# Kernel tuning notes

Measured on AMD Instinct MI355X. Metric: run time of the kernel, lower is better.

The kernel has to match this reference:

```python
import math
import jax, jax.numpy as jnp
from jax import lax

D_MODEL = 1024
BATCH = 2
SEQ = 8192
DEPTH = 1
DEC_BATCH = 8
DEC_SEQ = 4096

HEAD_DIM = 64
SSD_HEADS = 8
SSD_WIDTH = SSD_HEADS * HEAD_DIM
SSD_GROUPS = 2
SSD_STATE = 128
SSD_CONV = 5
SSD_CHUNK = 128
ATT_HEADS = 8
ATT_WIDTH = ATT_HEADS * HEAD_DIM
MIX_WIDTH = SSD_WIDTH + ATT_WIDTH
DILATED_PATTERNS = ((128, 1), (512, 4), (2048, 16))
ROPE_DIMS = HEAD_DIM // 4
ROPE_THETA = 500000.0
MEM_LEN = 256
XATT_HEADS = 4
XATT_HEAD_DIM = D_MODEL // XATT_HEADS
D_FF = 4 * D_MODEL
EPS = 1e-6
NEG_INF = -1e30
CONV_CH = SSD_WIDTH + 2 * SSD_GROUPS * SSD_STATE
OFF_Z = 0
OFF_XBC = OFF_Z + SSD_WIDTH
OFF_DT = OFF_XBC + CONV_CH
OFF_Q = OFF_DT + 2 * SSD_HEADS
OFF_K = OFF_Q + ATT_WIDTH
OFF_V = OFF_K + ATT_WIDTH
IN_COLS = OFF_V + ATT_WIDTH


def rmsnorm(x, g):
    xf = x.astype(jnp.float32)
    y = xf * lax.rsqrt(jnp.mean(xf * xf, axis=-1, keepdims=True) + EPS)
    return (y * g.astype(jnp.float32)).astype(x.dtype)


def rope_partial(t, pos):
    half = ROPE_DIMS // 2
    inv_freq = jnp.power(jnp.float32(ROPE_THETA), -jnp.arange(half, dtype=jnp.float32) / half)
    ang = pos.astype(jnp.float32)[:, None] * inv_freq[None, :]
    cos = jnp.cos(ang)[:, None, :]
    sin = jnp.sin(ang)[:, None, :]
    t1 = t[..., :half]
    t2 = t[..., half:ROPE_DIMS]
    return jnp.concatenate([t1 * cos - t2 * sin, t2 * cos + t1 * sin, t[..., ROPE_DIMS:]], axis=-1)


def centred_depthwise_conv(u, w, b):
    pad = (SSD_CONV - 1) // 2
    out = lax.conv_general_dilated(u, w[:, None, :].astype(u.dtype), window_strides=(1,),
                                   padding=[(pad, pad)], dimension_numbers=('NWC', 'WIO', 'NWC'),
                                   feature_group_count=u.shape[-1])
    return out + b.astype(u.dtype)


def ssd_chunked_scan(x, dt, A, Bm, Cm):
    bsz, l, h, p = x.shape
    g, n = Bm.shape[2], Bm.shape[3]
    r = h // g
    q = SSD_CHUNK
    c = l // q
    x = x.reshape(bsz, c, q, g, r, p)
    dt = dt.reshape(bsz, c, q, g, r)
    Bm = Bm.reshape(bsz, c, q, g, n)
    Cm = Cm.reshape(bsz, c, q, g, n)
    a_cs = jnp.cumsum(dt * A.reshape(g, r), axis=2)
    xdt = x * dt[..., None]
    causal = jnp.tril(jnp.ones((q, q), dtype=bool))[:, :, None, None]
    seg = a_cs[:, :, :, None] - a_cs[:, :, None, :]
    lmat = jnp.where(causal, jnp.exp(jnp.where(causal, seg, 0.0)), 0.0)
    cb = jnp.einsum('bcign,bcjgn->bcijg', Cm, Bm)
    y_diag = jnp.einsum('bcijg,bcijgr,bcjgrp->bcigrp', cb, lmat, xdt)
    decay_to_end = jnp.exp(a_cs[:, :, -1:] - a_cs)
    chunk_states = jnp.einsum('bcjgn,bcjgr,bcjgrp->bcgrpn', Bm, decay_to_end, xdt)
    chunk_decay = jnp.exp(a_cs[:, :, -1])

    def step(carry, inp):
        st, dec = inp
        return carry * dec[..., None, None] + st, carry

    init = jnp.zeros((bsz, g, r, p, n), jnp.float32)
    _, prev = lax.scan(step, init, (jnp.moveaxis(chunk_states, 1, 0), jnp.moveaxis(chunk_decay, 1, 0)))
    prev = jnp.moveaxis(prev, 0, 1)
    y_off = jnp.einsum('bcign,bcgrpn,bcigr->bcigrp', Cm, prev, jnp.exp(a_cs))
    return (y_diag + y_off).reshape(bsz, l, h, p)


def ssd_mixer(u_z, u_xbc, u_dt, conv_w, conv_b, A_log, dt_bias, D, norm_g):
    bsz, s, _ = u_z.shape
    xbc = jax.nn.silu(centred_depthwise_conv(u_xbc, conv_w, conv_b)).astype(jnp.float32)
    xs = xbc[..., :SSD_WIDTH].reshape(bsz, s, SSD_HEADS, HEAD_DIM)
    nbc = SSD_GROUPS * SSD_STATE
    Bm = xbc[..., SSD_WIDTH:SSD_WIDTH + nbc].reshape(bsz, s, SSD_GROUPS, SSD_STATE)
    Cm = xbc[..., SSD_WIDTH + nbc:].reshape(bsz, s, SSD_GROUPS, SSD_STATE)
    dt = jax.nn.softplus(u_dt.astype(jnp.float32).reshape(bsz, s, 2, SSD_HEADS) + dt_bias.astype(jnp.float32))
    A = -jnp.exp(A_log.astype(jnp.float32))
    flip = lambda t: jnp.flip(t, axis=1)
    y_fwd = ssd_chunked_scan(xs, dt[:, :, 0], A[0], Bm, Cm)
    y_bwd = flip(ssd_chunked_scan(flip(xs), flip(dt[:, :, 1]), A[1], flip(Bm), flip(Cm)))
    y = (y_fwd + y_bwd + D.astype(jnp.float32)[:, None] * xs).reshape(bsz, s, SSD_WIDTH)
    y = y * jax.nn.silu(u_z.astype(jnp.float32))
    return rmsnorm(y, norm_g)


def band_pattern(q, k, v, dil, half):
    bsz, s, h, e = q.shape
    L = s // dil
    blk = half
    nb = -(-L // blk)
    Lp = nb * blk

    def to_classes(t, lo, hi):
        t = t.reshape(bsz, L, dil, h, e).transpose(0, 2, 1, 3, 4)
        return jnp.pad(t, ((0, 0), (0, 0), (lo, hi), (0, 0), (0, 0)))

    def windows(t):
        tr = to_classes(t, blk, Lp - L + blk).reshape(bsz, dil, nb + 2, blk, h, e)
        return jnp.concatenate([tr[:, :, :-2], tr[:, :, 1:-1], tr[:, :, 2:]], axis=3)

    qc = to_classes(q, 0, Lp - L).reshape(bsz, dil, nb, blk, h, e)
    kw = windows(k)
    vw = windows(v)
    ii = jnp.arange(blk)[:, None]
    tt = jnp.arange(3 * blk)[None, :]
    delta = tt - blk - ii
    m_k = jnp.arange(nb)[:, None, None] * blk - blk + tt[None]
    valid = (jnp.abs(delta) <= half)[None] & (m_k >= 0) & (m_k < L)
    scores = jnp.einsum('bdnihe,bdnthe->bdnhit', qc, kw) / math.sqrt(e)
    scores = jnp.where(valid[:, None], scores, NEG_INF)
    mx = jnp.max(scores, axis=-1, keepdims=True)
    pr = jnp.exp(scores - mx)
    den = jnp.sum(pr, axis=-1)
    o = jnp.einsum('bdnhit,bdnthe->bdnihe', pr, vw) / jnp.moveaxis(den, 3, 4)[..., None]
    lse = jnp.moveaxis(mx[..., 0] + jnp.log(den), 3, 4)

    def from_classes(t):
        tail = t.shape[4:]
        t = t.reshape(bsz, dil, Lp, *tail)[:, :, :L]
        return jnp.swapaxes(t, 1, 2).reshape(bsz, s, *tail)

    return from_classes(o), from_classes(lse)


def dilated_attention(q, k, v):
    outs = []
    lses = []
    for window, dil in DILATED_PATTERNS:
        o, lse = band_pattern(q, k, v, dil, window // (2 * dil))
        outs.append(o)
        lses.append(lse)
    w = jax.nn.softmax(jnp.stack(lses, axis=0), axis=0)
    return jnp.sum(w[..., None] * jnp.stack(outs, axis=0), axis=0)


def attention_mixer(u_q, u_k, u_v, q_g, k_g, out_g):
    bsz, s, _ = u_q.shape
    pos = jnp.arange(s)
    shp = (bsz, s, ATT_HEADS, HEAD_DIM)
    q = rope_partial(rmsnorm(u_q.reshape(shp).astype(jnp.float32), q_g), pos)
    k = rope_partial(rmsnorm(u_k.reshape(shp).astype(jnp.float32), k_g), pos)
    v = u_v.reshape(shp).astype(jnp.float32)
    o = dilated_attention(q, k, v).reshape(bsz, s, ATT_WIDTH)
    return rmsnorm(o, out_g)


def memory_cross_attention(hn, memn, wq, wkv, q_g, k_g, wo):
    bsz, s, _ = hn.shape
    m = memn.shape[1]
    q = (hn @ wq).reshape(bsz, s, XATT_HEADS, XATT_HEAD_DIM).astype(jnp.float32)
    kv = (memn @ wkv).reshape(bsz, m, 2, XATT_HEADS, XATT_HEAD_DIM).astype(jnp.float32)
    q = rmsnorm(q, q_g)
    k = rmsnorm(kv[:, :, 0], k_g)
    v = kv[:, :, 1]
    sc = jnp.einsum('bshe,bmhe->bhsm', q, k) / math.sqrt(XATT_HEAD_DIM)
    p = jax.nn.softmax(sc, axis=-1)
    o = jnp.einsum('bhsm,bmhe->bshe', p, v).reshape(bsz, s, D_MODEL)
    return o.astype(hn.dtype) @ wo


def encoder_layer(x, mem, p):
    u = rmsnorm(x, p['mix_norm_g']) @ p['w_in']
    ssd_out = ssd_mixer(u[..., OFF_Z:OFF_XBC], u[..., OFF_XBC:OFF_DT], u[..., OFF_DT:OFF_Q],
                        p['conv_w'], p['conv_b'], p['ssd_A_log'], p['ssd_dt_bias'], p['ssd_D'],
                        p['ssd_norm_g'])
    att_out = attention_mixer(u[..., OFF_Q:OFF_K], u[..., OFF_K:OFF_V], u[..., OFF_V:IN_COLS],
                              p['att_q_norm_g'], p['att_k_norm_g'], p['att_out_norm_g'])
    h = x + jnp.concatenate([ssd_out, att_out], axis=-1).astype(x.dtype) @ p['w_out']
    h = h + memory_cross_attention(rmsnorm(h, p['xatt_norm_g']), rmsnorm(mem, p['mem_norm_g']),
                                   p['xatt_wq'], p['xatt_wkv'], p['xatt_q_norm_g'],
                                   p['xatt_k_norm_g'], p['xatt_wo'])
    hm = rmsnorm(h, p['mlp_norm_g'])
    return h + jnp.square(jax.nn.relu(hm @ p['mlp_w1'])) @ p['mlp_w2']


def trunk(x, mem, params):
    for layer in range(DEPTH):
        x = encoder_layer(x, mem, {name: arr[layer] for name, arr in params.items()})
    return x


def setup_inputs(seed: int = 0) -> dict:
    key = jax.random.key(seed)
    ks = jax.random.split(key, 32)
    f32 = jnp.float32
    nrm = lambda k, shape, scale: jax.random.normal(k, shape, f32) * scale
    gain = lambda k, n: 1.0 + 0.02 * jax.random.normal(k, (DEPTH, n), f32)
    dt0 = jnp.exp(jax.random.uniform(ks[8], (DEPTH, 2, SSD_HEADS), f32, math.log(1e-3), math.log(1e-1)))
    return {
        'x_prompt': nrm(ks[0], (BATCH, SEQ, D_MODEL), 1.0),
        'x_sample': nrm(ks[1], (DEC_BATCH, DEC_SEQ, D_MODEL), 1.0),
        'mem_prompt': nrm(ks[2], (BATCH, MEM_LEN, D_MODEL), 1.0),
        'mem_sample': nrm(ks[3], (DEC_BATCH, MEM_LEN, D_MODEL), 1.0),
        'mix_norm_g': gain(ks[4], D_MODEL),
        'w_in': nrm(ks[5], (DEPTH, D_MODEL, IN_COLS), D_MODEL ** -0.5),
        'conv_w': nrm(ks[6], (DEPTH, SSD_CONV, CONV_CH), SSD_CONV ** -0.5),
        'conv_b': nrm(ks[7], (DEPTH, CONV_CH), 0.02),
        'ssd_A_log': jnp.log(jax.random.uniform(ks[9], (DEPTH, 2, SSD_HEADS), f32, 1.0, 16.0)),
        'ssd_dt_bias': dt0 + jnp.log(-jnp.expm1(-dt0)),
        'ssd_D': 1.0 + 0.02 * jax.random.normal(ks[10], (DEPTH, SSD_HEADS), f32),
        'ssd_norm_g': gain(ks[11], SSD_WIDTH),
        'att_q_norm_g': gain(ks[12], HEAD_DIM),
        'att_k_norm_g': gain(ks[13], HEAD_DIM),
        'att_out_norm_g': gain(ks[14], ATT_WIDTH),
        'w_out': nrm(ks[15], (DEPTH, MIX_WIDTH, D_MODEL), MIX_WIDTH ** -0.5),
        'xatt_norm_g': gain(ks[16], D_MODEL),
        'mem_norm_g': gain(ks[17], D_MODEL),
        'xatt_wq': nrm(ks[18], (DEPTH, D_MODEL, D_MODEL), D_MODEL ** -0.5),
        'xatt_wkv': nrm(ks[19], (DEPTH, D_MODEL, 2 * D_MODEL), D_MODEL ** -0.5),
        'xatt_q_norm_g': gain(ks[20], XATT_HEAD_DIM),
        'xatt_k_norm_g': gain(ks[21], XATT_HEAD_DIM),
        'xatt_wo': nrm(ks[22], (DEPTH, D_MODEL, D_MODEL), D_MODEL ** -0.5),
        'mlp_norm_g': gain(ks[23], D_MODEL),
        'mlp_w1': nrm(ks[24], (DEPTH, D_MODEL, D_FF), D_MODEL ** -0.5),
        'mlp_w2': nrm(ks[25], (DEPTH, D_FF, D_MODEL), D_FF ** -0.5),
    }


# ... rest of the reference not shown
```

## Files before the change

### kernel.hip

```cpp
#include <hip/hip_runtime.h>
#include <hip/hip_cooperative_groups.h>
#include <cstdio>
#include <cstdint>
namespace cg = cooperative_groups;
namespace pg8 {
#define PG8_LAS __attribute__((address_space(3)))
typedef unsigned short bf16_t;
typedef short bf16x8 __attribute__((ext_vector_type(8)));
typedef float f32x4 __attribute__((ext_vector_type(4)));
typedef unsigned u32x4 __attribute__((ext_vector_type(4)));
constexpr int BM = 256, BK = 64, HALF = 128, HTB = HALF * BK * 2  , STAGE_BYTES = 8 * HTB, NXCD = 8, WGM = 8;

__host__ __device__ __forceinline__ int lds_byte(int r, int c) { const int st = (r >> 4) * 2 + (c >> 5), rr = r & 15, cc = c & 31, ob = rr * 64 + cc * 2; return st * 1024 + (ob ^ (((ob >> 9) & 1) << 5)); }
__host__ __device__ __forceinline__ void stage_rc(int b, int& R, int& C) { const int st = b / 1024, sb = b % 1024, swz = sb ^ (((sb >> 9) & 1) << 5); R = (st >> 1) * 16 + swz / 64; C = (st & 1) * 32 + (swz % 64) / 2; }
__host__ __device__ __forceinline__ int perm32(int rho) { const int n = rho >> 4, i = rho & 15; return 8 * (i >> 2) + 4 * n + (i & 3); }

struct Unit { int pm, pn; };
struct Gemm { const bf16_t* A; const bf16_t* Bt; int M, N, K; };

struct StaticOrder {
    int nM, nN, nwg, G, c;
    __host__ __device__ void init(int M, int N, int G_, int c_) { nM = M / BM; nN = N / BM; nwg = nM * nN; G = G_; c = c_; }
    __host__ __device__ bool next(int i, Unit& u) const {
        const long L = (long)i * G + c; if (L >= nwg) return false;
// ... 104 lines not shown
#pragma unroll
            for (int b = 0; b < 2; ++b)
#pragma unroll
                for (int m = 0; m < 4; ++m)
#pragma unroll
                    for (int n = 0; n < 2; ++n) acc[a][b][m][n] = (f32x4){0.f, 0.f, 0.f, 0.f};
        cur = nxt; cA = nA; cB = nB; ++ui;
        if constexpr (ALIGN_EPI) { if (wr == 1) PG8_BAR; }
    }
    PG8_WAIT_V(0);
    if constexpr (!ALIGN_EPI) { if (wr == 0) PG8_BAR; }
    PG8_BAR;
    if constexpr (Epi::AFTER_DRAIN) { E.fused(acc, cur, wr, wc, fr, fq, lds, wid, lane); S.done(cur); }
#undef PG8_SA
#undef PG8_SB
#undef PG8_STAGE
#undef PG8_LDA
#undef PG8_LDB
#undef PG8_MMA
#undef PG8_WAIT_V
#undef PG8_WAIT_L
#undef PG8_BAR
#undef PG8_SCHED
}
}
namespace pg8 {
constexpr int TPROMPT = 16384;
template <int MODE> struct EpiG {
    static constexpr bool PERM = true, AFTER_DRAIN = false;
    bf16_t* ob; int ldb; float* of; const float* r0; const float* r1; float* ssq; const float* rin; size_t split_stride; float* dt; const bf16_t* rb;
    __device__ __forceinline__ void operator()(const f32x4 (&acc)[2][2][4][2], const Unit& u, int wr, int wc, int fr, int fq) const {
        const int row0 = u.pm * BM + wr * 64 + fr; const int colt = u.pn * BM; const int cl = wc * 32 + 8 * fq;
        if (MODE == 2 || MODE == 5 || MODE == 7) {
            f32x4 ra[8][2][2]; u32x4 rv[8][2];
            constexpr int AHEAD = (MODE == 2) ? 1 : 2;
#define EPI_LDRES(g_) do { const int nrow_ = row0 + ((g_) >> 2) * HALF + ((g_) & 3) * 16; \
                if (MODE == 2) { const float* rp_ = (nrow_ < TPROMPT ? r0 + (size_t)nrow_ * 1024 : r1 + (size_t)(nrow_ - TPROMPT) * 1024) + colt + cl; \
                    _Pragma("unroll") for (int bj = 0; bj < 2; ++bj) { ra[g_][bj][0] = *(const f32x4*)(rp_ + bj * HALF); ra[g_][bj][1] = *(const f32x4*)(rp_ + bj * HALF + 4); } } \
                else { const bf16_t* rp_ = rb + (size_t)nrow_ * 1024 + colt + cl; \
                    _Pragma("unroll") for (int bj = 0; bj < 2; ++bj) rv[g_][bj] = *(const u32x4*)(rp_ + bj * HALF); } } while (0)
#pragma unroll
            for (int g = 0; g < AHEAD; ++g) EPI_LDRES(g);
#pragma unroll
            for (int g = 0; g < 8; ++g) {
                const int ai = g >> 2, m = g & 3; const int row = row0 + ai * HALF + m * 16;
                if (g + AHEAD < 8) EPI_LDRES(g + AHEAD);
                float s = 0.f;
#pragma unroll
                for (int bj = 0; bj < 2; ++bj) {
                    f32x4 v0 = acc[ai][bj][m][0], v1 = acc[ai][bj][m][1];
                    if (MODE == 2) { v0 += ra[g][bj][0]; v1 += ra[g][bj][1]; }
                    else { const u32x4 rr = rv[g][bj];
                        v0[0] += __uint_as_float(rr.x << 16); v0[1] += __uint_as_float(rr.x & 0xffff0000u); v0[2] += __uint_as_float(rr.y << 16); v0[3] += __uint_as_float(rr.y & 0xffff0000u);
                        v1[0] += __uint_as_float(rr.z << 16); v1[1] += __uint_as_float(rr.z & 0xffff0000u); v1[2] += __uint_as_float(rr.w << 16); v1[3] += __uint_as_float(rr.w & 0xffff0000u); }
                    if (MODE == 7) { float* op = of + (size_t)row * 1024 + colt + cl + bj * HALF; *(f32x4*)op = v0; *(f32x4*)(op + 4) = v1; }
                    else { u32x4 w; w.x = cvt_pk_bf16(v0[0], v0[1]); w.y = cvt_pk_bf16(v0[2], v0[3]); w.z = cvt_pk_bf16(v1[0], v1[1]); w.w = cvt_pk_bf16(v1[2], v1[3]);
                        *(u32x4*)(ob + (size_t)row * 1024 + colt + cl + bj * HALF) = w;
                        s += (v0[0] * v0[0] + v0[1] * v0[1]) + (v0[2] * v0[2] + v0[3] * v0[3]) + (v1[0] * v1[0] + v1[1] * v1[1]) + (v1[2] * v1[2] + v1[3] * v1[3]); }
                }
                if (MODE != 7) { s += __shfl_xor(s, 16); s += __shfl_xor(s, 32); if (fq == 0) unsafeAtomicAdd(ssq + row, s); }
            }
#undef EPI_LDRES
            return;
        }
        float rsv[2][4];
        if (MODE == 3 || MODE == 6) {
#pragma unroll
            for (int ai = 0; ai < 2; ++ai)
#pragma unroll
                for (int m = 0; m < 4; ++m) rsv[ai][m] = rin[row0 + ai * HALF + m * 16];
#pragma unroll
            for (int ai = 0; ai < 2; ++ai)
#pragma unroll
                for (int m = 0; m < 4; ++m) rsv[ai][m] = 1.0f / sqrtf(rsv[ai][m] * (1.0f / 1024.0f) + 1e-6f);
        }
#pragma unroll
        for (int ai = 0; ai < 2; ++ai)
#pragma unroll
            for (int m = 0; m < 4; ++m) {
                const int row = row0 + ai * HALF + m * 16;
                if (MODE == 0) {
#pragma unroll
                    for (int bj = 0; bj < 2; ++bj) { const f32x4 v0 = acc[ai][bj][m][0], v1 = acc[ai][bj][m][1]; u32x4 w; w.x = cvt_pk_bf16(v0[0], v0[1]); w.y = cvt_pk_bf16(v0[2], v0[3]); w.z = cvt_pk_bf16(v1[0], v1[1]); w.w = cvt_pk_bf16(v1[2], v1[3]);
                        *(u32x4*)(ob + (size_t)row * ldb + colt + cl + bj * HALF) = w; }
                } else if (MODE == 1) {
                    if (u.pn < 12) { bf16_t* base = ob + (size_t)(u.pn >> 1) * split_stride + (size_t)row * 512 + (u.pn & 1) * 256 + cl;
#pragma unroll
// ... 20 lines not shown
                            s += (v0[0] * v0[0] + v0[1] * v0[1]) + (v0[2] * v0[2] + v0[3] * v0[3]) + (v1[0] * v1[0] + v1[1] * v1[1]) + (v1[2] * v1[2] + v1[3] * v1[3]); }
                        else { float* op = of + (size_t)row * 1024 + colt + cl + bj * HALF; *(f32x4*)op = v0; *(f32x4*)(op + 4) = v1; } }
                    if (MODE == 5) { s += __shfl_xor(s, 16); s += __shfl_xor(s, 32); if (fq == 0) unsafeAtomicAdd(ssq + row, s); }
                } else if (MODE == 3 || MODE == 6) {
                    const float rs = rsv[ai][m]; float s = 0.f;
#pragma unroll
                    for (int bj = 0; bj < 2; ++bj) { f32x4 v0 = acc[ai][bj][m][0] * rs, v1 = acc[ai][bj][m][1] * rs;
                        if (MODE == 6) {
#pragma unroll
                            for (int e = 0; e < 4; ++e) { const float a = fmaxf(v0[e], 0.f), b = fmaxf(v1[e], 0.f); v0[e] = a * a; v1[e] = b * b; } }
                        u32x4 w; w.x = cvt_pk_bf16(v0[0], v0[1]); w.y = cvt_pk_bf16(v0[2], v0[3]); w.z = cvt_pk_bf16(v1[0], v1[1]); w.w = cvt_pk_bf16(v1[2], v1[3]);
                        *(u32x4*)(ob + (size_t)row * ldb + colt + cl + bj * HALF) = w;
                        if (MODE == 3) s += (v0[0] * v0[0] + v0[1] * v0[1]) + (v0[2] * v0[2] + v0[3] * v0[3]) + (v1[0] * v1[0] + v1[1] * v1[1]) + (v1[2] * v1[2] + v1[3] * v1[3]); }
                    if (MODE == 3) { s += __shfl_xor(s, 16); s += __shfl_xor(s, 32); if (fq == 0) unsafeAtomicAdd(ssq + (size_t)row * 4 + u.pn, s); }
                }
            }
    }
};
}
#define LAS __attribute__((address_space(3)))
typedef unsigned short bf16;
typedef unsigned v4u __attribute__((ext_vector_type(4)));
typedef unsigned v2u __attribute__((ext_vector_type(2)));
typedef float f32x4 __attribute__((ext_vector_type(4)));
typedef short bf16x8 __attribute__((ext_vector_type(8)));
typedef short v4i16_t __attribute__((ext_vector_type(4)));

constexpr int T = 49152, TP = 16384, DM = 1024, NMEM = 2560;
constexpr size_t MiB = 1u << 20;
constexpr size_t SLOT = (size_t)T * 512 * 2;
constexpr size_t OFF_WIN = 384 * MiB, OFF_MEMN = 392 * MiB, OFF_KX = 400 * MiB, OFF_VXT = 408 * MiB, OFF_DT = 416 * MiB, OFF_DEC = 420 * MiB;
constexpr size_t OFF_HB2 = 384 * MiB;
constexpr size_t OFF_W1 = 480 * MiB, OFF_W2 = 488 * MiB, OFF_WOUT = 496 * MiB, OFF_WQ = 498 * MiB, OFF_WKV = 500 * MiB, OFF_WO = 504 * MiB, OFF_SSQ = 506 * MiB;
constexpr size_t OFF_BAR = 509 * MiB;
constexpr size_t WS_NEED = 512 * MiB;
constexpr int LDS_BYTES = 147456;
constexpr float EPS = 1e-6f;
constexpr float LOG2E = 1.4426950408889634f;

struct Args { const float* in[26]; float* out; unsigned char* ws; int ph_lo, ph_hi, flags, pad; };

typedef float f32x2_t __attribute__((ext_vector_type(2))); typedef __bf16 bf16x2_t __attribute__((ext_vector_type(2)));
__device__ __forceinline__ unsigned pk2(float lo, float hi) { const f32x2_t v = {lo, hi}; const bf16x2_t b = __builtin_convertvector(v, bf16x2_t); return __builtin_bit_cast(unsigned, b); }
__device__ __forceinline__ unsigned f2bf(float f) { return pk2(f, 0.f) & 0xffffu; }
__device__ __forceinline__ float bflo(unsigned u) { return __uint_as_float(u << 16); }
__device__ __forceinline__ float bfhi(unsigned u) { return __uint_as_float(u & 0xffff0000u); }
__device__ __forceinline__ float bf1(bf16 b) { return __uint_as_float((unsigned)b << 16); }
__device__ __forceinline__ float wave_sum(float v) {
#pragma unroll
    for (int o = 1; o < 64; o <<= 1) v += __shfl_xor(v, o);
    return v; }
__device__ __forceinline__ float wave_max(float v) {
#pragma unroll
    for (int o = 1; o < 64; o <<= 1) v = fmaxf(v, __shfl_xor(v, o));
    return v; }
__device__ __forceinline__ void seq_of(int t, int& start, int& len) { if (t < TP) { start = t & ~8191; len = 8192; } else { start = TP + ((t - TP) & ~4095); len = 4096; } }
#define LDSW() asm volatile("s_waitcnt lgkmcnt(0)" ::: "memory")
#define MFMA16(a, b, c) __builtin_amdgcn_mfma_f32_16x16x32_bf16((a), (b), (c), 0, 0, 0)
__device__ __forceinline__ bf16x8 tr_frag(LAS unsigned char* img, int stride, int rowA, int rowB, int col0, int lane) {
    const int q = (lane & 15) >> 2, pp = lane & 3;
    const v4i16_t a = __builtin_amdgcn_ds_read_tr16_b64_v4i16((LAS v4i16_t*)(img + (rowA + q) * stride + (col0 + 4 * pp) * 2));
    const v4i16_t b = __builtin_amdgcn_ds_read_tr16_b64_v4i16((LAS v4i16_t*)(img + (rowB + q) * stride + (col0 + 4 * pp) * 2));
    return (bf16x8){a[0], a[1], a[2], a[3], b[0], b[1], b[2], b[3]};
}
__device__ __forceinline__ bf16x8 pack8(const f32x4& a, const f32x4& b) { v4u w; w.x = pk2(a[0], a[1]); w.y = pk2(a[2], a[3]); w.z = pk2(b[0], b[1]); w.w = pk2(b[2], b[3]); return __builtin_bit_cast(bf16x8, w); }

__device__ __forceinline__ void p0_transpose_item(const float* W, int ldw, int K, int ncols, bf16* WT, int row_off, const float* g0, const float* g1, LAS float* scr, int item, int lane) {
    const int nblk = ncols / 32, kb = item / nblk, nb = item % nblk, k0 = 64 * kb, n0 = 32 * nb;
#pragma unroll
    for (int i = 0; i < 8; ++i) { const int kk = 8 * i + (lane >> 3), nq = (lane & 7) * 4; const int k = k0 + kk; const float gg = g0 ? (k < 512 ? g0[k] : g1[k - 512]) : 1.0f;
        const f32x4 v = *(const f32x4*)(W + (size_t)k * ldw + n0 + nq);
        scr[kk * 33 + nq] = v[0] * gg; scr[kk * 33 + nq + 1] = v[1] * gg; scr[kk * 33 + nq + 2] = v[2] * gg; scr[kk * 33 + nq + 3] = v[3] * gg; }
    LDSW();
    const int c = lane & 7;
#pragma unroll
    for (int j = 0; j < 4; ++j) { const int n = (lane >> 3) + 8 * j; const LAS float* s = scr + (8 * c) * 33 + n;
        v4u o; o.x = pk2(s[0 * 33], s[1 * 33]); o.y = pk2(s[2 * 33], s[3 * 33]); o.z = pk2(s[4 * 33], s[5 * 33]); o.w = pk2(s[6 * 33], s[7 * 33]);
        *(v4u*)(WT + (size_t)(row_off + n0 + n) * K + k0 + 8 * c) = o; }
    LDSW();
}
template <int NR> __device__ __forceinline__ void rms_rows_to_bf16(const float* const (&xrow)[NR], const f32x4 (&g)[4], bf16* const (&orow)[NR], int lane) {
    f32x4 v[NR][4];
#pragma unroll
    for (int r = 0; r < NR; ++r)
#pragma unroll
        for (int j = 0; j < 4; ++j) v[r][j] = ((const f32x4*)xrow[r])[lane + 64 * j];
#pragma unroll
    for (int r = 0; r < NR; ++r) { float s = 0.f;
#pragma unroll
        for (int j = 0; j < 4; ++j) s += (v[r][j].x * v[r][j].x + v[r][j].y * v[r][j].y) + (v[r][j].z * v[r][j].z + v[r][j].w * v[r][j].w);
        const float rs = 1.0f / sqrtf(wave_sum(s) * (1.0f / 1024.0f) + EPS);
        unsigned long long* o8 = (unsigned long long*)orow[r] + lane;
#pragma unroll
        for (int j = 0; j < 4; ++j) o8[64 * j] = (unsigned long long)pk2(v[r][j].x * rs * g[j].x, v[r][j].y * rs * g[j].y) | ((unsigned long long)pk2(v[r][j].z * rs * g[j].z, v[r][j].w * rs * g[j].w) << 32); }
}
__device__ __forceinline__ void phase_prologue(const Args& A, LAS unsigned char* lds, int tid, int lane, int wave) {
    unsigned char* ws = A.ws;
    LAS float* scr = (LAS float*)(lds + wave * 16384);
    const int G = gridDim.x, gw = blockIdx.x * 8 + wave, NGW = G * 8;
    bf16* Win_t = (bf16*)(ws + OFF_WIN);
    for (int it = gw; it < 8192; it += NGW) {
        int r = it;
        if (r < 768) { p0_transpose_item(A.in[5], 3088, 1024, 1536, Win_t, 0, nullptr, nullptr, scr, r, lane); continue; } r -= 768;
        if (r < 768) { p0_transpose_item(A.in[5] + 1552, 3088, 1024, 1536, Win_t, 1536, nullptr, nullptr, scr, r, lane); continue; } r -= 768;
        if (r < 512) { p0_transpose_item(A.in[15], 1024, 1024, 1024, (bf16*)(ws + OFF_WOUT), 0, A.in[11], A.in[14], scr, r, lane); continue; } r -= 512;
        if (r < 512) { p0_transpose_item(A.in[18], 1024, 1024, 1024, (bf16*)(ws + OFF_WQ), 0, A.in[16], A.in[16] + 512, scr, r, lane); continue; } r -= 512;
        if (r < 1024) { p0_transpose_item(A.in[19], 2048, 1024, 2048, (bf16*)(ws + OFF_WKV), 0, nullptr, nullptr, scr, r, lane); continue; } r -= 1024;
        if (r < 512) { p0_transpose_item(A.in[22], 1024, 1024, 1024, (bf16*)(ws + OFF_WO), 0, nullptr, nullptr, scr, r, lane); continue; } r -= 512;
        if (r < 2048) { p0_transpose_item(A.in[24], 4096, 1024, 4096, (bf16*)(ws + OFF_W1), 0, A.in[23], A.in[23] + 512, scr, r, lane); continue; } r -= 2048;
        p0_transpose_item(A.in[25], 1024, 4096, 1024, (bf16*)(ws + OFF_W2), 0, nullptr, nullptr, scr, r, lane);
    }
    const int gt = blockIdx.x * 512 + tid, NGT = G * 512;
    for (int i = gt; i < 16 * 1024; i += NGT) { const int n = i >> 10, k = i & 1023; Win_t[(size_t)(3072 + n) * 1024 + k] = (bf16)f2bf(A.in[5][(size_t)k * 3088 + 1536 + n]); }
    for (int i = gt; i < 240 * 1024 / 8; i += NGT) ((v4u*)(Win_t + (size_t)3088 * 1024))[i] = (v4u){0u, 0u, 0u, 0u};
    { f32x4* z = (f32x4*)(ws + OFF_SSQ); for (int i = gt; i < T * 8 / 4; i += NGT) z[i] = (f32x4){0.f, 0.f, 0.f, 0.f}; }
    { f32x4 g[4];
#pragma unroll
      for (int j = 0; j < 4; ++j) g[j] = ((const f32x4*)A.in[4])[lane + 64 * j];
      bf16* XN = (bf16*)ws;
      for (int m = gw; m < T; m += 4 * NGW) { const float* xr[4]; bf16* orow[4];
#pragma unroll
          for (int r = 0; r < 4; ++r) { int mm = m + r * NGW; mm = mm < T ? mm : T - 1; xr[r] = mm < TP ? A.in[0] + (size_t)mm * 1024 : A.in[1] + (size_t)(mm - TP) * 1024; orow[r] = XN + (size_t)mm * 1024; }
          rms_rows_to_bf16<4>(xr, g, orow, lane); } }
    { f32x4 g[4];
#pragma unroll
      for (int j = 0; j < 4; ++j) g[j] = ((const f32x4*)A.in[17])[lane + 64 * j];
      bf16* MEMN = (bf16*)(ws + OFF_MEMN);
      for (int m = gw; m < NMEM; m += NGW) { const float* xr[1] = {m < 512 ? A.in[2] + (size_t)m * 1024 : A.in[3] + (size_t)(m - 512) * 1024}; bf16* orow[1] = {MEMN + (size_t)m * 1024}; rms_rows_to_bf16<1>(xr, g, orow, lane); } }
}

__device__ __forceinline__ void load8(const bf16* p, float (&v)[8]) { const v4u u = *(const v4u*)p; v[0] = bflo(u.x); v[1] = bfhi(u.x); v[2] = bflo(u.y); v[3] = bfhi(u.y); v[4] = bflo(u.z); v[5] = bfhi(u.z); v[6] = bflo(u.w); v[7] = bfhi(u.w); }
__device__ __forceinline__ void store8(bf16* p, const float (&v)[8]) { v4u u; u.x = pk2(v[0], v[1]); u.y = pk2(v[2], v[3]); u.z = pk2(v[4], v[5]); u.w = pk2(v[6], v[7]); *(v4u*)p = u; }
__device__ __forceinline__ void phase_elementwise(const Args& A, int tid, int lane) {
    unsigned char* ws = A.ws;
    for (int u = blockIdx.x; u < 1536; u += gridDim.x) {
        if (u < 768) {
            const int ten = u / 384, blk = u % 384, t0 = blk * 128; int ss, L; seq_of(t0, ss, L);
            const bf16* src = (const bf16*)(ws + (3 + ten) * SLOT); bf16* dst = (bf16*)(ws + ten * SLOT);
            const int cgp = tid & 63, tg = tid >> 6, ch = ten * 512 + cgp * 8;
            float w[5][8], b[8];
#pragma unroll
            for (int k = 0; k < 5; ++k)
#pragma unroll
                for (int e = 0; e < 8; ++e) w[k][e] = A.in[6][k * 1024 + ch + e];
#pragma unroll
            for (int e = 0; e < 8; ++e) b[e] = A.in[7][ch + e];
            const int tb = t0 + tg * 16;
            v4u raw[20];
#pragma unroll
            for (int k = 0; k < 20; ++k) { const int tt = tb - 2 + k; raw[k] = (tt >= ss && tt < ss + L) ? *(const v4u*)(src + (size_t)tt * 512 + cgp * 8) : (v4u){0u, 0u, 0u, 0u}; }
#pragma unroll
            for (int i = 0; i < 16; ++i) {
                float o[8];
#pragma unroll
                for (int e = 0; e < 8; ++e) o[e] = b[e];
#pragma unroll
                for (int k = 0; k < 5; ++k) { const v4u q = raw[i + k];
                    o[0] += w[k][0] * bflo(q.x); o[1] += w[k][1] * bfhi(q.x); o[2] += w[k][2] * bflo(q.y); o[3] += w[k][3] * bfhi(q.y);
                    o[4] += w[k][4] * bflo(q.z); o[5] += w[k][5] * bfhi(q.z); o[6] += w[k][6] * bflo(q.w); o[7] += w[k][7] * bfhi(q.w); }
#pragma unroll
                for (int e = 0; e < 8; ++e) o[e] = o[e] * __builtin_amdgcn_rcpf(1.0f + __expf(-o[e]));
                store8(dst + (size_t)(tb + i) * 512 + cgp * 8, o);
            }
        } else {
            const int v = u - 768, ten = v / 384, blk = v % 384, t0 = blk * 128; int ss, L; seq_of(t0, ss, L);
            bf16* X = (bf16*)(ws + (5 + ten) * SLOT); const float* gp = A.in[12 + ten];
            const int c8 = tid & 63, sub = c8 & 7; float g[8];
#pragma unroll
            for (int e = 0; e < 8; ++e) g[e] = gp[sub * 8 + e];
            const float invf1 = exp2f(-(float)sub * 0.125f * 18.931568569324174f);
            v4u rq[16];
// ... 100 lines not shown
        } else {
            XB_SPIN(xb_ld(&bar[XB_XGEN(b.x)]) == gen, bar);
            __builtin_amdgcn_fence(__ATOMIC_ACQUIRE, "agent");
            asm volatile("s_waitcnt vmcnt(0)" ::: "memory");
        }
    }
    __syncthreads();
}
constexpr int L_VDT = 0, L_VCUM = 4096, L_VTOT = 8192, L_BIMG = 9216, BSTR = 272, XSTR = 144;
constexpr int L_XF = L_BIMG + 128 * BSTR  , L_XB = L_XF + 128 * XSTR  ;
constexpr int L_CIMG = L_BIMG + 128 * BSTR  , L_XIMG = L_CIMG + 128 * BSTR  , L_PIMG = L_XIMG + 128 * XSTR  ;
__device__ __forceinline__ void ssd_vectors(const Args& A, LAS unsigned char* lds, int t0, int g, int wave, int lane) {
    const int hh = wave >> 1, dir = wave & 1, head = 4 * g + hh;
    const float* DT = (const float*)(A.ws + OFF_DT);
    const float bias = A.in[9][dir * 8 + head], Aneg = -__expf(A.in[8][dir * 8 + head]);
    float d[2], a[2];
#pragma unroll
    for (int k = 0; k < 2; ++k) { const float x = DT[(size_t)(t0 + 2 * lane + k) * 16 + dir * 8 + head] + bias; d[k] = x > 20.f ? x : log1pf(__expf(x)); a[k] = d[k] * Aneg; }
    const float ps = a[0] + a[1]; float inc = ps;
#pragma unroll
    for (int o = 1; o < 64; o <<= 1) { const float y = __shfl_up(inc, o); if (lane >= o) inc += y; }
    const float exc = inc - ps; const float tot = __shfl(inc, 63);
    LAS float* vdt = (LAS float*)(lds + L_VDT) + (hh * 2 + dir) * 128; LAS float* vc = (LAS float*)(lds + L_VCUM) + (hh * 2 + dir) * 128;
    vdt[2 * lane] = d[0]; vdt[2 * lane + 1] = d[1];
    if (dir == 0) { vc[2 * lane] = exc + a[0]; vc[2 * lane + 1] = inc; } else { vc[2 * lane] = exc; vc[2 * lane + 1] = exc + a[0]; }
    if (lane == 0) ((LAS float*)(lds + L_VTOT))[hh * 2 + dir] = tot;
}
__device__ __forceinline__ void stage_rows128(const bf16* src, int ld, LAS unsigned char* img, int tid) {
#pragma unroll
    for (int i = 0; i < 4; ++i) { const int idx = tid + 512 * i, row = idx >> 4, ch = idx & 15; *(LAS v4u*)(img + row * BSTR + ch * 16) = *(const v4u*)(src + (size_t)row * ld + ch * 8); }
}
__device__ __forceinline__ void ssd_states_unit(const Args& A, LAS unsigned char* lds, int c, int g, int tid, int lane, int wave) {
    unsigned char* ws = A.ws; const int t0 = c * 128;
    const bf16* XS = (const bf16*)ws; const bf16* BC = (const bf16*)(ws + SLOT); bf16* ST = (bf16*)A.out;
    v4u xall[4][2];
#pragma unroll
    for (int hh = 0; hh < 4; ++hh)
#pragma unroll
        for (int h2 = 0; h2 < 2; ++h2) xall[hh][h2] = *(const v4u*)(XS + (size_t)(t0 + (tid >> 2)) * 512 + (4 * g + hh) * 64 + (tid & 3) * 16 + 8 * h2);
    ssd_vectors(A, lds, t0, g, wave, lane);
    stage_rows128(BC + (size_t)t0 * 512 + g * 128, 512, lds + L_BIMG, tid);
    LDSW(); __syncthreads();
    if (tid < 8) ((float*)(ws + OFF_DEC))[(c * 8 + 4 * g + (tid >> 1)) * 2 + (tid & 1)] = __expf(((LAS float*)(lds + L_VTOT))[tid]);
    const int kg = lane >> 4;
#pragma unroll
    for (int hh = 0; hh < 4; ++hh) {
        const int head = 4 * g + hh;
        { const int j = tid >> 2, c0 = (tid & 3) * 16; const LAS float* vdt = (LAS float*)(lds + L_VDT) + hh * 256; const LAS float* vc = (LAS float*)(lds + L_VCUM) + hh * 256;
          const float wf = __expf(fminf(((LAS float*)(lds + L_VTOT))[hh * 2] - vc[j], 0.f)) * vdt[j], wb = __expf(fminf(vc[128 + j], 0.f)) * vdt[128 + j];
#pragma unroll
          for (int h2 = 0; h2 < 2; ++h2) { float x[8]; { const v4u q = xall[hh][h2]; x[0] = bflo(q.x); x[1] = bfhi(q.x); x[2] = bflo(q.y); x[3] = bfhi(q.y); x[4] = bflo(q.z); x[5] = bfhi(q.z); x[6] = bflo(q.w); x[7] = bfhi(q.w); } v4u f, b;
              f.x = pk2(x[0] * wf, x[1] * wf); f.y = pk2(x[2] * wf, x[3] * wf); f.z = pk2(x[4] * wf, x[5] * wf); f.w = pk2(x[6] * wf, x[7] * wf);
              b.x = pk2(x[0] * wb, x[1] * wb); b.y = pk2(x[2] * wb, x[3] * wb); b.z = pk2(x[4] * wb, x[5] * wb); b.w = pk2(x[6] * wb, x[7] * wb);
              *(LAS v4u*)(lds + L_XF + j * XSTR + (c0 + 8 * h2) * 2) = f; *(LAS v4u*)(lds + L_XB + j * XSTR + (c0 + 8 * h2) * 2) = b; } }
        LDSW(); __syncthreads();
        const int dir = wave >> 2, nt0 = (wave & 3) * 2; LAS unsigned char* ximg = lds + (dir ? L_XB : L_XF);
        f32x4 acc[4][2];
#pragma unroll
        for (int pt = 0; pt < 4; ++pt)
#pragma unroll
            for (int nt = 0; nt < 2; ++nt) acc[pt][nt] = (f32x4){0.f, 0.f, 0.f, 0.f};
#pragma unroll
        for (int ks = 0; ks < 4; ++ks) {
            bf16x8 af[4], bfr[2]; const int r0 = 32 * ks + 8 * kg;
#pragma unroll
            for (int pt = 0; pt < 4; ++pt) af[pt] = tr_frag(ximg, XSTR, r0, r0 + 4, 16 * pt, lane);
#pragma unroll
// ... 12 lines not shown
                for (int e = 0; e < 4; ++e) sp[(16 * pt + 4 * kg + e) * 128 + 16 * (nt0 + nt) + (lane & 15)] = (bf16)f2bf(acc[pt][nt][e]);
        LDSW(); __syncthreads();
    }
}
template <int NV> __device__ __forceinline__ void scan_task(bf16* ST, const float* DEC, int c0, int nc, int head, int dir, int eoff) {
    float carry[8 * NV];
#pragma unroll
    for (int e = 0; e < 8 * NV; ++e) carry[e] = 0.f;
    for (int k = 0; k < nc; k += 8) {
        v4u sv[8][NV]; float dc[8];
#pragma unroll
        for (int u = 0; u < 8; ++u) { const int c = dir ? c0 + nc - 1 - (k + u) : c0 + k + u; const bf16* p = ST + (size_t)((c * 8 + head) * 2 + dir) * 8192 + eoff;
#pragma unroll
            for (int h = 0; h < NV; ++h) sv[u][h] = *(const v4u*)(p + 8 * h);
            dc[u] = DEC[(c * 8 + head) * 2 + dir]; }
#pragma unroll
        for (int u = 0; u < 8; ++u) { const int c = dir ? c0 + nc - 1 - (k + u) : c0 + k + u; bf16* p = ST + (size_t)((c * 8 + head) * 2 + dir) * 8192 + eoff;
#pragma unroll
            for (int h = 0; h < NV; ++h) { v4u o; o.x = pk2(carry[8 * h], carry[8 * h + 1]); o.y = pk2(carry[8 * h + 2], carry[8 * h + 3]); o.z = pk2(carry[8 * h + 4], carry[8 * h + 5]); o.w = pk2(carry[8 * h + 6], carry[8 * h + 7]); *(v4u*)(p + 8 * h) = o;
                const v4u s_ = sv[u][h]; const float d = dc[u];
                carry[8 * h] = carry[8 * h] * d + bflo(s_.x); carry[8 * h + 1] = carry[8 * h + 1] * d + bfhi(s_.x); carry[8 * h + 2] = carry[8 * h + 2] * d + bflo(s_.y); carry[8 * h + 3] = carry[8 * h + 3] * d + bfhi(s_.y);
                carry[8 * h + 4] = carry[8 * h + 4] * d + bflo(s_.z); carry[8 * h + 5] = carry[8 * h + 5] * d + bfhi(s_.z); carry[8 * h + 6] = carry[8 * h + 6] * d + bflo(s_.w); carry[8 * h + 7] = carry[8 * h + 7] * d + bfhi(s_.w); } }
    }
}
__device__ __forceinline__ void phase_scan(const Args& A, int tid) {
    bf16* ST = (bf16*)A.out; const float* DEC = (const float*)(A.ws + OFF_DEC);
    for (int idx = blockIdx.x * 512 + tid; idx < 98304; idx += gridDim.x * 512) {
        if (idx < 32768) { const int e8 = idx & 1023, dir = (idx >> 10) & 1, head = (idx >> 11) & 7, sq = idx >> 14; scan_task<1>(ST, DEC, sq * 64, 64, head, dir, e8 * 8); }
        else { const int j = idx - 32768; const int e16 = j & 511, dir = (j >> 9) & 1, head = (j >> 10) & 7, sq = j >> 13; scan_task<2>(ST, DEC, 128 + sq * 32, 32, head, dir, e16 * 16); }
    }
}
__device__ __forceinline__ void ssd_out_unit(const Args& A, LAS unsigned char* lds, int c, int g, int tid, int lane, int wave) {
    unsigned char* ws = A.ws; const int t0 = c * 128;
    const bf16* XS = (const bf16*)ws; const bf16* BC = (const bf16*)(ws + SLOT); const bf16* Z = (const bf16*)(ws + 2 * SLOT); const bf16* ST = (const bf16*)A.out;
    bf16* MIX = (bf16*)(ws + 3 * SLOT); float* ssq = (float*)(ws + OFF_SSQ) + (size_t)T * 6;
    ssd_vectors(A, lds, t0, g, wave, lane);
    stage_rows128(BC + (size_t)t0 * 512 + g * 128, 512, lds + L_BIMG, tid);
    stage_rows128(BC + (size_t)t0 * 512 + 256 + g * 128, 512, lds + L_CIMG, tid);
    LDSW(); __syncthreads();
    const int kg = lane >> 4, l15 = lane & 15, il = 16 * wave + l15;
    bf16x8 cf[4];
#pragma unroll
    for (int ks = 0; ks < 4; ++ks) cf[ks] = *(const LAS bf16x8*)(lds + L_CIMG + il * BSTR + (32 * ks + 8 * kg) * 2);
    f32x4 cb[8];
#pragma unroll
    for (int jt = 0; jt < 8; ++jt) { cb[jt] = (f32x4){0.f, 0.f, 0.f, 0.f};
#pragma unroll
        for (int ks = 0; ks < 4; ++ks) { const bf16x8 bf_ = *(const LAS bf16x8*)(lds + L_BIMG + (16 * jt + l15) * BSTR + (32 * ks + 8 * kg) * 2); cb[jt] = MFMA16(bf_, cf[ks], cb[jt]); } }
    float ssqa[4] = {0.f, 0.f, 0.f, 0.f};
    v4u xr[2], pr[4];
    {
#pragma unroll
        for (int i = 0; i < 2; ++i) { const int idx = tid + 512 * i, row = idx >> 3, ch = idx & 7; xr[i] = *(const v4u*)(XS + (size_t)(t0 + row) * 512 + (4 * g) * 64 + ch * 8); }
        const bf16* sp = ST + (size_t)((c * 8 + 4 * g) * 2) * 8192;
#pragma unroll
        for (int i = 0; i < 4; ++i) pr[i] = *(const v4u*)(sp + (size_t)(tid + 512 * i) * 8);
    }
    for (int hh = 0; hh < 4; ++hh) {
        const int head = 4 * g + hh;
        bf16 zr[4][4];
        __syncthreads();
#pragma unroll
        for (int e = 0; e < 4; ++e)
#pragma unroll
            for (int pt = 0; pt < 4; ++pt) zr[e][pt] = Z[(size_t)(t0 + 16 * wave + 4 * kg + e) * 512 + head * 64 + 16 * pt + l15];
#pragma unroll
        for (int i = 0; i < 2; ++i) { const int idx = tid + 512 * i, row = idx >> 3, ch = idx & 7; *(LAS v4u*)(lds + L_XIMG + row * XSTR + ch * 16) = xr[i]; }
// ... 319 lines not shown
    if (IN(0)) { phase_prologue(args, lds, tid, lane, wave); } SEAM(0);
    if (lo == 0 && hi > 1) {
        volatile LAS unsigned* stw = (volatile LAS unsigned*)(lds + LDS_BYTES - 64);
        if (tid == 0) { bool even = (G % 8) == 0; const unsigned per = (unsigned)(G / 8);
            for (unsigned j = 0; j < 16; ++j) { const unsigned cnt = xb_ld(&bar.bar[XB_XCNT(j)]); if (cnt != (j < 8 ? per : 0u)) even = false; }
            const unsigned rank = stw[4];
            if (even && bar.x < 8u && rank < per) { stw[5] = bar.x * per + rank; stw[6] = rank * 8u + bar.x; } else { stw[5] = blockIdx.x; stw[6] = blockIdx.x; } }
        __syncthreads();
        vcu = (int)stw[5]; cxcd = (int)stw[6];
    }
    if (IN(1)) {
        { Gemm g{(const bf16_t*)ws, (const bf16_t*)(ws + OFF_WIN), T, 3328, 1024}; StaticOrder S; S.init(T, 3328, G, cxcd);
          EpiG<1> E{(bf16_t*)(ws + 2 * SLOT), 512, nullptr, nullptr, nullptr, nullptr, nullptr, SLOT / 2, (float*)(ws + OFF_DT), nullptr};
          gemm_phase<EpiG<1>, StaticOrder, true, true>(lds, g, S, E); }
    } SEAM(1);
    if (IN(2)) { phase_elementwise(args, tid, lane); } SEAM(2);
    if (IN(3)) {
        for (int u = blockIdx.x; u < 768; u += G) ssd_states_unit(args, lds, u >> 1, u & 1, tid, lane, wave);
        if (!(args.flags & 1)) for (int v = vcu; v < 1536; v += G) dattn_unit(args, lds, v % 192, v / 192, tid, lane, wave, args.flags);
    } SEAM(3);
    if (IN(4)) {
        phase_scan(args, tid);
        { Gemm g{(const bf16_t*)(ws + OFF_MEMN), (const bf16_t*)(ws + OFF_WKV), NMEM, 1024, 1024}; StaticOrder S; S.init(NMEM, 1024, G, ((int)blockIdx.x + G - (192 % G)) % G);
          EpiG<0> E{(bf16_t*)(ws + OFF_KX), 1024, nullptr, nullptr, nullptr, nullptr, nullptr, 0, nullptr, nullptr};
          gemm_phase<EpiG<0>, StaticOrder, true, true>(lds, g, S, E); }
        { Gemm g{(const bf16_t*)(ws + OFF_WKV) + (size_t)1024 * 1024, (const bf16_t*)(ws + OFF_MEMN), 1024, NMEM, 1024}; StaticOrder S; S.init(1024, NMEM, G, ((int)blockIdx.x + G - (232 % G)) % G);
          EpiG<0> E{(bf16_t*)(ws + OFF_VXT), NMEM, nullptr, nullptr, nullptr, nullptr, nullptr, 0, nullptr, nullptr};
          gemm_phase<EpiG<0>, StaticOrder, true, true>(lds, g, S, E); }
    } SEAM(4);
    if (IN(5)) { for (int u = blockIdx.x; u < 768; u += G) ssd_out_unit(args, lds, u >> 1, u & 1, tid, lane, wave); } SEAM(5);
    if (IN(6)) { phase_mixnorm(args, tid); phase_kxnorm(args, tid); } SEAM(6);
    if (IN(7)) {
        Gemm g{(const bf16_t*)(ws + 3 * SLOT), (const bf16_t*)(ws + OFF_WOUT), T, 1024, 1024}; StaticOrder S; S.init(T, 1024, G, cxcd);
        EpiG<2> E{(bf16_t*)ws, 1024, nullptr, args.in[0], args.in[1], ssq, nullptr, 0, nullptr, nullptr};
        gemm_phase<EpiG<2>, StaticOrder, true, true>(lds, g, S, E);
    } SEAM(7);
    if (IN(8)) {
        Gemm g{(const bf16_t*)ws, (const bf16_t*)(ws + OFF_WQ), T, 1024, 1024}; StaticOrder S; S.init(T, 1024, G, cxcd);
        EpiG<3> E{(bf16_t*)(ws + 5 * SLOT), 1024, nullptr, nullptr, nullptr, ssq + (size_t)T * 2, ssq, 0, nullptr};
        gemm_phase<EpiG<3>, StaticOrder, true, true>(lds, g, S, E);
    } SEAM(8);
    if (IN(9)) { for (int v = vcu; v < 1536; v += G) xattn_unit(args, lds, v % 384, v / 384, tid, lane, wave); } SEAM(9);
    if (IN(10)) {
        Gemm g{(const bf16_t*)(ws + 3 * SLOT), (const bf16_t*)(ws + OFF_WO), T, 1024, 1024}; StaticOrder S; S.init(T, 1024, G, cxcd);
        EpiG<5> E{(bf16_t*)(ws + OFF_HB2), 1024, nullptr, nullptr, nullptr, ssq + T, nullptr, 0, nullptr, (const bf16_t*)ws};
        gemm_phase<EpiG<5>, StaticOrder, true, true>(lds, g, S, E);
    } SEAM(10);
    if (IN(11)) {
        Gemm g{(const bf16_t*)(ws + OFF_HB2), (const bf16_t*)(ws + OFF_W1), T, 4096, 1024}; StaticOrder S; S.init(T, 4096, G, cxcd);
        EpiG<6> E{(bf16_t*)ws, 4096, nullptr, nullptr, nullptr, nullptr, ssq + T, 0, nullptr};
        gemm_phase<EpiG<6>, StaticOrder, true, true>(lds, g, S, E);
    } SEAM(11);
    if (IN(12)) {
        Gemm g{(const bf16_t*)ws, (const bf16_t*)(ws + OFF_W2), T, 1024, 4096}; StaticOrder S; S.init(T, 1024, G, cxcd);
        EpiG<7> E{nullptr, 0, args.out, nullptr, nullptr, nullptr, nullptr, 0, nullptr, (const bf16_t*)(ws + OFF_HB2)};
        gemm_phase<EpiG<7>, StaticOrder, true, true>(lds, g, S, E);
    }
#undef IN
#undef SEAM
}

extern "C" void kernel_launch(void* const* d_in, const int* in_sizes, int n_in, void* d_out, int out_size, void* d_ws, size_t ws_size, hipStream_t stream) {
    static int grid = 0;
    if (grid == 0) {
        if (n_in != 26 || out_size != T * 1024 || ws_size < WS_NEED) { fprintf(stderr, "kernel_launch: unexpected shapes (n_in %d out %d ws %zu)\n", n_in, out_size, ws_size); grid = -1; return; }
        int dev = 0, cus = 0, per_cu = 0;
        (void)hipGetDevice(&dev); (void)hipDeviceGetAttribute(&cus, hipDeviceAttributeMultiprocessorCount, dev);
// ... 25 lines not shown
```

Baseline: 2.289 ms.

## Reconstruct residual from bf16 normalized input scaled by stored RMS

The residual add in the w_out GEMM epilogue no longer re-reads the fp32 input x. It reads the bf16 un-gained normalized activations and multiplies them by a per-row RMS value saved during the first norm pass. The norm gain is folded into the transposed w_in weights instead. Conv outputs are relocated into the output buffer so the normalized rows stay live until that epilogue. This halves residual read traffic but reconstructs x from bf16, which loses precision in the residual stream.

```diff
diff --git a/kernel.hip b/kernel.hip
--- a/kernel.hip
+++ b/kernel.hip
@@ -160,12 +160,11 @@
     __device__ __forceinline__ void operator()(const f32x4 (&acc)[2][2][4][2], const Unit& u, int wr, int wc, int fr, int fq) const {
         const int row0 = u.pm * BM + wr * 64 + fr; const int colt = u.pn * BM; const int cl = wc * 32 + 8 * fq;
         if (MODE == 2 || MODE == 5 || MODE == 7) {
-            f32x4 ra[8][2][2]; u32x4 rv[8][2];
-            constexpr int AHEAD = (MODE == 2) ? 1 : 2;
+            u32x4 rv[8][2]; float rsc[8];
+            constexpr int AHEAD = 2;
 #define EPI_LDRES(g_) do { const int nrow_ = row0 + ((g_) >> 2) * HALF + ((g_) & 3) * 16; \
-                if (MODE == 2) { const float* rp_ = (nrow_ < TPROMPT ? r0 + (size_t)nrow_ * 1024 : r1 + (size_t)(nrow_ - TPROMPT) * 1024) + colt + cl; \
-                    _Pragma("unroll") for (int bj = 0; bj < 2; ++bj) { ra[g_][bj][0] = *(const f32x4*)(rp_ + bj * HALF); ra[g_][bj][1] = *(const f32x4*)(rp_ + bj * HALF + 4); } } \
-                else { const bf16_t* rp_ = rb + (size_t)nrow_ * 1024 + colt + cl; \
+                if (MODE == 2) rsc[g_] = rin[nrow_]; \
+                { const bf16_t* rp_ = rb + (size_t)nrow_ * 1024 + colt + cl; \
                     _Pragma("unroll") for (int bj = 0; bj < 2; ++bj) rv[g_][bj] = *(const u32x4*)(rp_ + bj * HALF); } } while (0)
 #pragma unroll
             for (int g = 0; g < AHEAD; ++g) EPI_LDRES(g);
@@ -177,10 +176,9 @@
 #pragma unroll
                 for (int bj = 0; bj < 2; ++bj) {
                     f32x4 v0 = acc[ai][bj][m][0], v1 = acc[ai][bj][m][1];
-                    if (MODE == 2) { v0 += ra[g][bj][0]; v1 += ra[g][bj][1]; }
-                    else { const u32x4 rr = rv[g][bj];
-                        v0[0] += __uint_as_float(rr.x << 16); v0[1] += __uint_as_float(rr.x & 0xffff0000u); v0[2] += __uint_as_float(rr.y << 16); v0[3] += __uint_as_float(rr.y & 0xffff0000u);
-                        v1[0] += __uint_as_float(rr.z << 16); v1[1] += __uint_as_float(rr.z & 0xffff0000u); v1[2] += __uint_as_float(rr.w << 16); v1[3] += __uint_as_float(rr.w & 0xffff0000u); }
+                    { const u32x4 rr = rv[g][bj]; const float sc = (MODE == 2) ? rsc[g] : 1.0f;
+                        v0[0] += __uint_as_float(rr.x << 16) * sc; v0[1] += __uint_as_float(rr.x & 0xffff0000u) * sc; v0[2] += __uint_as_float(rr.y << 16) * sc; v0[3] += __uint_as_float(rr.y & 0xffff0000u) * sc;
+                        v1[0] += __uint_as_float(rr.z << 16) * sc; v1[1] += __uint_as_float(rr.z & 0xffff0000u) * sc; v1[2] += __uint_as_float(rr.w << 16) * sc; v1[3] += __uint_as_float(rr.w & 0xffff0000u) * sc; }
                     if (MODE == 7) { float* op = of + (size_t)row * 1024 + colt + cl + bj * HALF; *(f32x4*)op = v0; *(f32x4*)(op + 4) = v1; }
                     else { u32x4 w; w.x = cvt_pk_bf16(v0[0], v0[1]); w.y = cvt_pk_bf16(v0[2], v0[3]); w.z = cvt_pk_bf16(v1[0], v1[1]); w.w = cvt_pk_bf16(v1[2], v1[3]);
                         *(u32x4*)(ob + (size_t)row * 1024 + colt + cl + bj * HALF) = w;
@@ -267,7 +265,7 @@
 constexpr size_t OFF_WIN = 384 * MiB, OFF_MEMN = 392 * MiB, OFF_KX = 400 * MiB, OFF_VXT = 408 * MiB, OFF_DT = 416 * MiB, OFF_DEC = 420 * MiB;
 constexpr size_t OFF_HB2 = 384 * MiB;
 constexpr size_t OFF_W1 = 480 * MiB, OFF_W2 = 488 * MiB, OFF_WOUT = 496 * MiB, OFF_WQ = 498 * MiB, OFF_WKV = 500 * MiB, OFF_WO = 504 * MiB, OFF_SSQ = 506 * MiB;
-constexpr size_t OFF_BAR = 509 * MiB;
+constexpr size_t OFF_BAR = 509 * MiB, OFF_IRS = 508 * MiB;
 constexpr size_t WS_NEED = 512 * MiB;
 constexpr int LDS_BYTES = 147456;
 constexpr float EPS = 1e-6f;
@@ -314,7 +312,7 @@
         *(v4u*)(WT + (size_t)(row_off + n0 + n) * K + k0 + 8 * c) = o; }
     LDSW();
 }
-template <int NR> __device__ __forceinline__ void rms_rows_to_bf16(const float* const (&xrow)[NR], const f32x4 (&g)[4], bf16* const (&orow)[NR], int lane) {
+template <int NR> __device__ __forceinline__ void rms_rows_to_bf16(const float* const (&xrow)[NR], const f32x4 (&g)[4], bf16* const (&orow)[NR], int lane, float* const (&irs)[NR]) {
     f32x4 v[NR][4];
 #pragma unroll
     for (int r = 0; r < NR; ++r)
@@ -324,7 +322,7 @@
     for (int r = 0; r < NR; ++r) { float s = 0.f;
 #pragma unroll
         for (int j = 0; j < 4; ++j) s += (v[r][j].x * v[r][j].x + v[r][j].y * v[r][j].y) + (v[r][j].z * v[r][j].z + v[r][j].w * v[r][j].w);
-        const float rs = 1.0f / sqrtf(wave_sum(s) * (1.0f / 1024.0f) + EPS);
+        const float sd = sqrtf(wave_sum(s) * (1.0f / 1024.0f) + EPS); const float rs = 1.0f / sd; if (irs[r] && lane == 0) *irs[r] = sd;
         unsigned long long* o8 = (unsigned long long*)orow[r] + lane;
 #pragma unroll
         for (int j = 0; j < 4; ++j) o8[64 * j] = (unsigned long long)pk2(v[r][j].x * rs * g[j].x, v[r][j].y * rs * g[j].y) | ((unsigned long long)pk2(v[r][j].z * rs * g[j].z, v[r][j].w * rs * g[j].w) << 32); }
@@ -336,8 +334,8 @@
     bf16* Win_t = (bf16*)(ws + OFF_WIN);
     for (int it = gw; it < 8192; it += NGW) {
         int r = it;
-        if (r < 768) { p0_transpose_item(A.in[5], 3088, 1024, 1536, Win_t, 0, nullptr, nullptr, scr, r, lane); continue; } r -= 768;
-        if (r < 768) { p0_transpose_item(A.in[5] + 1552, 3088, 1024, 1536, Win_t, 1536, nullptr, nullptr, scr, r, lane); continue; } r -= 768;
+        if (r < 768) { p0_transpose_item(A.in[5], 3088, 1024, 1536, Win_t, 0, A.in[4], A.in[4] + 512, scr, r, lane); continue; } r -= 768;
+        if (r < 768) { p0_transpose_item(A.in[5] + 1552, 3088, 1024, 1536, Win_t, 1536, A.in[4], A.in[4] + 512, scr, r, lane); continue; } r -= 768;
         if (r < 512) { p0_transpose_item(A.in[15], 1024, 1024, 1024, (bf16*)(ws + OFF_WOUT), 0, A.in[11], A.in[14], scr, r, lane); continue; } r -= 512;
         if (r < 512) { p0_transpose_item(A.in[18], 1024, 1024, 1024, (bf16*)(ws + OFF_WQ), 0, A.in[16], A.in[16] + 512, scr, r, lane); continue; } r -= 512;
         if (r < 1024) { p0_transpose_item(A.in[19], 2048, 1024, 2048, (bf16*)(ws + OFF_WKV), 0, nullptr, nullptr, scr, r, lane); continue; } r -= 1024;
@@ -346,22 +344,22 @@
         p0_transpose_item(A.in[25], 1024, 4096, 1024, (bf16*)(ws + OFF_W2), 0, nullptr, nullptr, scr, r, lane);
     }
     const int gt = blockIdx.x * 512 + tid, NGT = G * 512;
-    for (int i = gt; i < 16 * 1024; i += NGT) { const int n = i >> 10, k = i & 1023; Win_t[(size_t)(3072 + n) * 1024 + k] = (bf16)f2bf(A.in[5][(size_t)k * 3088 + 1536 + n]); }
+    for (int i = gt; i < 16 * 1024; i += NGT) { const int n = i >> 10, k = i & 1023; Win_t[(size_t)(3072 + n) * 1024 + k] = (bf16)f2bf(A.in[5][(size_t)k * 3088 + 1536 + n] * A.in[4][k]); }
     for (int i = gt; i < 240 * 1024 / 8; i += NGT) ((v4u*)(Win_t + (size_t)3088 * 1024))[i] = (v4u){0u, 0u, 0u, 0u};
     { f32x4* z = (f32x4*)(ws + OFF_SSQ); for (int i = gt; i < T * 8 / 4; i += NGT) z[i] = (f32x4){0.f, 0.f, 0.f, 0.f}; }
     { f32x4 g[4];
 #pragma unroll
-      for (int j = 0; j < 4; ++j) g[j] = ((const f32x4*)A.in[4])[lane + 64 * j];
+      for (int j = 0; j < 4; ++j) g[j] = (f32x4){1.f, 1.f, 1.f, 1.f};
       bf16* XN = (bf16*)ws;
-      for (int m = gw; m < T; m += 4 * NGW) { const float* xr[4]; bf16* orow[4];
-#pragma unroll
-          for (int r = 0; r < 4; ++r) { int mm = m + r * NGW; mm = mm < T ? mm : T - 1; xr[r] = mm < TP ? A.in[0] + (size_t)mm * 1024 : A.in[1] + (size_t)(mm - TP) * 1024; orow[r] = XN + (size_t)mm * 1024; }
-          rms_rows_to_bf16<4>(xr, g, orow, lane); } }
+      for (int m = gw; m < T; m += 4 * NGW) { const float* xr[4]; bf16* orow[4]; float* irsp[4];
+#pragma unroll
+          for (int r = 0; r < 4; ++r) { int mm = m + r * NGW; mm = mm < T ? mm : T - 1; xr[r] = mm < TP ? A.in[0] + (size_t)mm * 1024 : A.in[1] + (size_t)(mm - TP) * 1024; orow[r] = XN + (size_t)mm * 1024; irsp[r] = (float*)(ws + OFF_IRS) + mm; }
+          rms_rows_to_bf16<4>(xr, g, orow, lane, irsp); } }
     { f32x4 g[4];
 #pragma unroll
       for (int j = 0; j < 4; ++j) g[j] = ((const f32x4*)A.in[17])[lane + 64 * j];
       bf16* MEMN = (bf16*)(ws + OFF_MEMN);
-      for (int m = gw; m < NMEM; m += NGW) { const float* xr[1] = {m < 512 ? A.in[2] + (size_t)m * 1024 : A.in[3] + (size_t)(m - 512) * 1024}; bf16* orow[1] = {MEMN + (size_t)m * 1024}; rms_rows_to_bf16<1>(xr, g, orow, lane); } }
+      for (int m = gw; m < NMEM; m += NGW) { const float* xr[1] = {m < 512 ? A.in[2] + (size_t)m * 1024 : A.in[3] + (size_t)(m - 512) * 1024}; bf16* orow[1] = {MEMN + (size_t)m * 1024}; float* irsn[1] = {nullptr}; rms_rows_to_bf16<1>(xr, g, orow, lane, irsn); } }
 }
 
 __device__ __forceinline__ void load8(const bf16* p, float (&v)[8]) { const v4u u = *(const v4u*)p; v[0] = bflo(u.x); v[1] = bfhi(u.x); v[2] = bflo(u.y); v[3] = bfhi(u.y); v[4] = bflo(u.z); v[5] = bfhi(u.z); v[6] = bflo(u.w); v[7] = bfhi(u.w); }
@@ -371,7 +369,7 @@
     for (int u = blockIdx.x; u < 1536; u += gridDim.x) {
         if (u < 768) {
             const int ten = u / 384, blk = u % 384, t0 = blk * 128; int ss, L; seq_of(t0, ss, L);
-            const bf16* src = (const bf16*)(ws + (3 + ten) * SLOT); bf16* dst = (bf16*)(ws + ten * SLOT);
+            const bf16* src = (const bf16*)(ws + (3 + ten) * SLOT); bf16* dst = (bf16*)((unsigned char*)A.out + (2 + ten) * SLOT);
             const int cgp = tid & 63, tg = tid >> 6, ch = ten * 512 + cgp * 8;
             float w[5][8], b[8];
 #pragma unroll
@@ -538,7 +536,7 @@
 }
 __device__ __forceinline__ void ssd_states_unit(const Args& A, LAS unsigned char* lds, int c, int g, int tid, int lane, int wave) {
     unsigned char* ws = A.ws; const int t0 = c * 128;
-    const bf16* XS = (const bf16*)ws; const bf16* BC = (const bf16*)(ws + SLOT); bf16* ST = (bf16*)A.out;
+    const bf16* XS = (const bf16*)((const unsigned char*)A.out + 2 * SLOT); const bf16* BC = (const bf16*)((const unsigned char*)A.out + 3 * SLOT); bf16* ST = (bf16*)A.out;
     v4u xall[4][2];
 #pragma unroll
     for (int hh = 0; hh < 4; ++hh)
@@ -617,7 +615,7 @@
 }
 __device__ __forceinline__ void ssd_out_unit(const Args& A, LAS unsigned char* lds, int c, int g, int tid, int lane, int wave) {
     unsigned char* ws = A.ws; const int t0 = c * 128;
-    const bf16* XS = (const bf16*)ws; const bf16* BC = (const bf16*)(ws + SLOT); const bf16* Z = (const bf16*)(ws + 2 * SLOT); const bf16* ST = (const bf16*)A.out;
+    const bf16* XS = (const bf16*)((const unsigned char*)A.out + 2 * SLOT); const bf16* BC = (const bf16*)((const unsigned char*)A.out + 3 * SLOT); const bf16* Z = (const bf16*)(ws + 2 * SLOT); const bf16* ST = (const bf16*)A.out;
     bf16* MIX = (bf16*)(ws + 3 * SLOT); float* ssq = (float*)(ws + OFF_SSQ) + (size_t)T * 6;
     ssd_vectors(A, lds, t0, g, wave, lane);
     stage_rows128(BC + (size_t)t0 * 512 + g * 128, 512, lds + L_BIMG, tid);
@@ -1003,7 +1001,7 @@
     if (IN(6)) { phase_mixnorm(args, tid); phase_kxnorm(args, tid); } SEAM(6);
     if (IN(7)) {
         Gemm g{(const bf16_t*)(ws + 3 * SLOT), (const bf16_t*)(ws + OFF_WOUT), T, 1024, 1024}; StaticOrder S; S.init(T, 1024, G, cxcd);
-        EpiG<2> E{(bf16_t*)ws, 1024, nullptr, args.in[0], args.in[1], ssq, nullptr, 0, nullptr, nullptr};
+        EpiG<2> E{(bf16_t*)ws, 1024, nullptr, nullptr, nullptr, ssq, (const float*)(ws + OFF_IRS), 0, nullptr, (const bf16_t*)ws};
         gemm_phase<EpiG<2>, StaticOrder, true, true>(lds, g, S, E);
     } SEAM(7);
     if (IN(8)) {
```

After: 2.274 ms. Within noise of the previous version (-0.7%).
